# Performance work log

Measured on AMD Instinct MI355X. Metric: run time of the kernel, lower is better.

The kernel has to match this reference:

```python
import math
import functools
import jax
import jax.numpy as jnp
from jax import lax
import numpy as np

D_MODEL = 2048
BATCH = 4
SEQ = 4096
DEPTH = 2

GRID_W = 64
CTX_LEN = 256
CHUNK = 64
CONV_K = 3
N_MOD = 9
N_BRANCH = 3
D_FF = 11 * D_MODEL // 4
SSD_HEAD_DIM = 64
SSD_INNER = D_MODEL // 2
SSD_HEADS = SSD_INNER // SSD_HEAD_DIM
SSD_GROUPS = 4
SSD_HPG = SSD_HEADS // SSD_GROUPS
SSD_STATE = 64
SSD_XBC = SSD_INNER + 2 * SSD_GROUPS * SSD_STATE
ML_WIDTH = D_MODEL // 4
ML_HEADS = 4
ML_HEAD_DIM = ML_WIDTH // ML_HEADS
GLA_WIDTH = D_MODEL // 4
GLA_HEADS = 4
GLA_DV = GLA_WIDTH // GLA_HEADS
GLA_KEY_WIDTH = GLA_WIDTH // 2
GLA_DK = GLA_KEY_WIDTH // GLA_HEADS
GLA_RANK = 16
GLA_TAU = 16.0
DEEPNORM_ALPHA = (2 * DEPTH) ** 0.25
DEEPNORM_BETA = (8 * DEPTH) ** -0.25
EPS = 1e-5
IN_SIZES = (SSD_INNER, SSD_XBC, 2 * SSD_HEADS,
            ML_WIDTH, ML_WIDTH, ML_WIDTH, ML_WIDTH, 4 * ML_HEADS,
            GLA_KEY_WIDTH, GLA_KEY_WIDTH, GLA_WIDTH, GLA_WIDTH, 2 * GLA_RANK,
            N_BRANCH * D_MODEL)
IN_TOTAL = sum(IN_SIZES)


def _split(t, sizes):
    idx = [int(s) for s in np.cumsum(sizes)[:-1]]
    return jnp.split(t, idx, axis=-1)


def _chunks(t):
    return t.reshape(t.shape[0], t.shape[1] // CHUNK, CHUNK, *t.shape[2:])


def _causal_mask():
    return jnp.tril(jnp.ones((CHUNK, CHUNK), dtype=bool))


def layer_norm(x, g, b):
    xf = x.astype(jnp.float32)
    mu = jnp.mean(xf, axis=-1, keepdims=True)
    var = jnp.mean(jnp.square(xf - mu), axis=-1, keepdims=True)
    return ((xf - mu) * lax.rsqrt(var + EPS)).astype(x.dtype) * g + b


def group_norm(y, w, groups, center):
    shp = y.shape
    yf = y.astype(jnp.float32).reshape(*shp[:-1], groups, shp[-1] // groups)
    if center:
        yf = yf - jnp.mean(yf, axis=-1, keepdims=True)
    yf = yf * lax.rsqrt(jnp.mean(jnp.square(yf), axis=-1, keepdims=True) + EPS)
    return yf.reshape(shp).astype(y.dtype) * w


def swiglu(u, w_in, w_out):
    a, g = jnp.split(u @ w_in, 2, axis=-1)
    return (jax.nn.silu(g) * a) @ w_out


def short_conv(u, uc, w, b):
    bsz, T, ch = u.shape
    rows = T // GRID_W
    grid = u.reshape(bsz, rows, GRID_W, ch)
    y = lax.conv_general_dilated(grid, w[:, :, None, :], window_strides=(1, 1), padding='SAME',
                                 dimension_numbers=('NHWC', 'HWIO', 'NHWC'), feature_group_count=ch)
    yc = lax.conv_general_dilated(uc, w[1][:, None, :], window_strides=(1,), padding='SAME',
                                  dimension_numbers=('NWC', 'WIO', 'NWC'), feature_group_count=ch)
    return y.reshape(bsz, T, ch) + b, yc + b


def ssd_chunked(x, dt, bm, cm, state, need_out, a):
    out_dtype = x.dtype
    bsz, T = x.shape[:2]
    x, dt, bm, cm = (_chunks(t.astype(jnp.float32)) for t in (x, dt, bm, cm))
    acum = jnp.cumsum(dt * a, axis=2)
    a_end = acum[:, :, -1]
    w_end = jnp.exp(a_end[:, :, None] - acum) * dt
    s_loc = jnp.einsum('bclgn,bclgh,bclghp->bcghpn', bm, w_end, x)

    def step(h, inp):
        dec, s = inp
        return h * jnp.exp(dec)[..., None, None] + s, h

    h_fin, h_in = lax.scan(step, state, (jnp.moveaxis(a_end, 1, 0), jnp.moveaxis(s_loc, 1, 0)))
    if not need_out:
        return None, h_fin
    h_in = jnp.moveaxis(h_in, 0, 1)
    seg = acum[:, :, :, None] - acum[:, :, None, :]
    decay = jnp.exp(jnp.where(_causal_mask()[:, :, None, None], seg, -jnp.inf))
    cb = jnp.einsum('bclgn,bcsgn->bclsg', cm, bm)
    y = jnp.einsum('bclsg,bclsgh,bcsgh,bcsghp->bclghp', cb, decay, dt, x)
    y = y + jnp.einsum('bclgn,bcghpn,bclgh->bclghp', cm, h_in, jnp.exp(acum))
    return y.reshape(bsz, T, *y.shape[3:]).astype(out_dtype), h_fin


def mlstm_chunked(q, k, v, i_pre, f_pre, state, need_out):
    out_dtype = v.dtype
    bsz, T = v.shape[:2]
    q, k, v, ig, fg = (_chunks(t.astype(jnp.float32)) for t in (q, k, v, i_pre, f_pre))
    q = q * (ML_HEAD_DIM ** -0.5)
    b = jnp.cumsum(jax.nn.log_sigmoid(fg), axis=2)
    b_end = b[:, :, -1]
    a = b_end[:, :, None] - b + ig
    m_loc = jnp.max(a, axis=2)
    w = jnp.exp(a - m_loc[:, :, None])
    c_loc = jnp.einsum('bcjh,bcjhv,bcjhk->bchvk', w, v, k)
    n_loc = jnp.einsum('bcjh,bcjhk->bchk', w, k)

    def step(carry, inp):
        c_st, n_st, m_st = carry
        be, ml, cl, nl = inp
        m_new = jnp.maximum(be + m_st, ml)
        f_old = jnp.exp(be + m_st - m_new)
        f_new = jnp.exp(ml - m_new)
        new = (f_old[..., None, None] * c_st + f_new[..., None, None] * cl,
               f_old[..., None] * n_st + f_new[..., None] * nl,
               m_new)
        return new, carry

    fin, ent = lax.scan(step, state, tuple(jnp.moveaxis(t, 1, 0) for t in (b_end, m_loc, c_loc, n_loc)))
    if not need_out:
        return None, fin
    c_in, n_in, m_in = (jnp.moveaxis(t, 0, 1) for t in ent)
    dmat = b[:, :, :, None, :] - b[:, :, None, :, :] + ig[:, :, None, :, :]
    dmat = jnp.where(_causal_mask()[:, :, None], dmat, -jnp.inf)
    g = b + m_in[:, :, None, :]
    m_t = jnp.maximum(jnp.max(dmat, axis=3), g)
    s = jnp.exp(dmat - m_t[:, :, :, None, :]) * jnp.einsum('bcthk,bcjhk->bctjh', q, k)
    g_w = jnp.exp(g - m_t)
    num = jnp.einsum('bctjh,bcjhv->bcthv', s, v) + g_w[..., None] * jnp.einsum('bcthk,bchvk->bcthv', q, c_in)
    den = jnp.sum(s, axis=3) + g_w * jnp.einsum('bcthk,bchk->bcth', q, n_in)
    h = num / jnp.maximum(jnp.abs(den), jnp.exp(-m_t))[..., None]
    return h.reshape(bsz, T, *h.shape[3:]).astype(out_dtype), fin


def gla_chunked(q, k, v, log_a, state, need_out):
    out_dtype = v.dtype
    bsz, T = v.shape[:2]
    q, k, v, log_a = (_chunks(t.astype(jnp.float32)) for t in (q, k, v, log_a))
    q = q * (GLA_DK ** -0.5)
    b = jnp.cumsum(log_a, axis=2)
    b_end = b[:, :, -1]
    s_loc = jnp.einsum('bcjhk,bcjhv->bchkv', k * jnp.exp(b_end[:, :, None] - b), v)

    def step(s_st, inp):
        be, sl = inp
        return jnp.exp(be)[..., None] * s_st + sl, s_st

    s_fin, s_in = lax.scan(step, state, (jnp.moveaxis(b_end, 1, 0), jnp.moveaxis(s_loc, 1, 0)))
    if not need_out:
        return None, s_fin
    s_in = jnp.moveaxis(s_in, 0, 1)
    q_d = q * jnp.exp(b)
    k_d = k * jnp.exp(-b)
    att = jnp.where(_causal_mask(), jnp.einsum('bcthk,bcjhk->bchtj', q_d, k_d), 0.0)
    o = jnp.einsum('bchtj,bcjhv->bcthv', att, v) + jnp.einsum('bcthk,bchkv->bcthv', q_d, s_in)
    return o.reshape(bsz, T, *o.shape[3:]).astype(out_dtype), s_fin


def bidirectional(fn_f, fn_b, ctx_f, lat_f, ctx_b, lat_b, state0, need_ctx_out):
    rev = lambda ts: tuple(jnp.flip(t, axis=1) for t in ts)
    yc_f, s_f = fn_f(*ctx_f, state0, need_ctx_out)
    yl_f, _ = fn_f(*lat_f, s_f, True)
    yc_b, s_b = fn_b(*rev(ctx_b), state0, need_ctx_out)
    yl_b, _ = fn_b(*rev(lat_b), s_b, True)
    y_lat = yl_f + jnp.flip(yl_b, axis=1)
    y_ctx = (yc_f + jnp.flip(yc_b, axis=1)) if need_ctx_out else None
    return y_lat, y_ctx


def ssd_branch(lat, ctx, need_ctx_out, conv_w, conv_b, dt_bias, a_log, d_skip, norm_w, w_br):
    (z, xbc, dt), (zc, xbcc, dtc) = lat, ctx
    xbc, xbcc = short_conv(xbc, xbcc, conv_w, conv_b)

    def prep(t_xbc, t_dt):
        bsz, T = t_xbc.shape[:2]
        xs, bm, cm = _split(jax.nn.silu(t_xbc), (SSD_INNER, SSD_GROUPS * SSD_STATE, SSD_GROUPS * SSD_STATE))
        dts = jax.nn.softplus(t_dt.reshape(bsz, T, 2, SSD_GROUPS, SSD_HPG).astype(jnp.float32)
                              + dt_bias.reshape(2, SSD_GROUPS, SSD_HPG).astype(jnp.float32))
        return (xs.reshape(bsz, T, SSD_GROUPS, SSD_HPG, SSD_HEAD_DIM),
                bm.reshape(bsz, T, SSD_GROUPS, SSD_STATE),
                cm.reshape(bsz, T, SSD_GROUPS, SSD_STATE),
                dts[:, :, 0], dts[:, :, 1])

    xs, bm, cm, dt_f, dt_b = prep(xbc, dt)
    xsc, bmc, cmc, dtc_f, dtc_b = prep(xbcc, dtc)
    a = -jnp.exp(a_log.astype(jnp.float32)).reshape(2, SSD_GROUPS, SSD_HPG)
    state0 = jnp.zeros((xs.shape[0], SSD_GROUPS, SSD_HPG, SSD_HEAD_DIM, SSD_STATE), jnp.float32)
    y, yc = bidirectional(functools.partial(ssd_chunked, a=a[0]), functools.partial(ssd_chunked, a=a[1]),
                          (xsc, dtc_f, bmc, cmc), (xs, dt_f, bm, cm),
                          (xsc, dtc_b, bmc, cmc), (xs, dt_b, bm, cm), state0, need_ctx_out)

    def finish(yy, xx, zz):
        yy = (yy + d_skip.reshape(SSD_GROUPS, SSD_HPG, 1) * xx).reshape(zz.shape)
        return group_norm(yy * jax.nn.silu(zz), norm_w, SSD_GROUPS, False) @ w_br

    return finish(y, xs, z), (finish(yc, xsc, zc) if need_ctx_out else None)


def mlstm_branch(lat, ctx, need_ctx_out, conv_w, conv_b, gate_b, norm_w, w_br):
    (q, k, v, o, g), (qc, kc, vc, oc, gc) = lat, ctx
    qk, qkc = short_conv(jnp.concatenate([q, k], axis=-1), jnp.concatenate([qc, kc], axis=-1), conv_w, conv_b)

    def prep(t_qk, t_v, t_g):
        bsz, T = t_v.shape[:2]
        hq, hk = jnp.split(jax.nn.silu(t_qk), 2, axis=-1)
        hd = (bsz, T, ML_HEADS, ML_HEAD_DIM)
        gates = t_g.reshape(bsz, T, 2, 2, ML_HEADS) + gate_b
        return hq.reshape(hd), hk.reshape(hd), t_v.reshape(hd), gates

    hq, hk, hv, gt = prep(qk, v, g)
    hqc, hkc, hvc, gtc = prep(qkc, vc, gc)
    bsz = hq.shape[0]
    state0 = (jnp.zeros((bsz, ML_HEADS, ML_HEAD_DIM, ML_HEAD_DIM), jnp.float32),
              jnp.zeros((bsz, ML_HEADS, ML_HEAD_DIM), jnp.float32),
# ... rest of the reference not shown
```

## Files before the change

### kernel.hip

```cpp
#include <hip/hip_runtime.h>
#include <cstdio>
#include <cstdint>

#ifndef MK_PER_PHASE
#define MK_PER_PHASE 0
#endif
#ifndef PROBE
#define PROBE 0
#endif

namespace pg8 {
#define PG8_LAS __attribute__((address_space(3)))
typedef unsigned short bf16_t;
typedef short bf16x8 __attribute__((ext_vector_type(8)));
typedef float f32x4 __attribute__((ext_vector_type(4)));
typedef unsigned u32x4 __attribute__((ext_vector_type(4)));
constexpr int BM = 256, BK = 64, HALF = 128, HTB = HALF * BK * 2, STAGE_BYTES = 8 * HTB, NXCD = 8, WGM = 8;

__host__ __device__ __forceinline__ int lds_byte(int r, int c) { const int st = (r >> 4) * 2 + (c >> 5), rr = r & 15, cc = c & 31, ob = rr * 64 + cc * 2; return st * 1024 + (ob ^ (((ob >> 9) & 1) << 5)); }
__host__ __device__ __forceinline__ void stage_rc(int b, int& R, int& C) { const int st = b / 1024, sb = b % 1024, swz = sb ^ (((sb >> 9) & 1) << 5); R = (st >> 1) * 16 + swz / 64; C = (st & 1) * 32 + (swz % 64) / 2; }
__host__ __device__ __forceinline__ int perm32(int rho) { const int n = rho >> 4, i = rho & 15; return 8 * (i >> 2) + 4 * n + (i & 3); }

struct Unit { int pm, pn; };
struct Gemm { const bf16_t* A; const bf16_t* Bt; int M, N, K, lda, ldb; };
// ... 330 lines not shown
            asm volatile("s_waitcnt vmcnt(0)" ::: "memory");
        } else {
            XB_SPIN(xb_ld(&bar[XB_XGEN(b.x)]) == gen, bar);
            __builtin_amdgcn_fence(__ATOMIC_ACQUIRE, "agent");
            asm volatile("s_waitcnt vmcnt(0)" ::: "memory");
        }
    }
    __syncthreads();
}

struct Args { const float* in[29]; float* out; unsigned char* ws; int ph_lo, ph_hi; };
enum { I_X = 0, I_C, I_CTX, I_CCTX, I_WMOD, I_BMOD, I_LNG, I_LNB, I_FWIN, I_FWOUT, I_WIN, I_MERGEB, I_SCW, I_SCB, I_SDTB, I_SALOG, I_SD, I_SNW,
       I_MCW, I_MCB, I_MGB, I_MNW, I_GW2, I_GB2, I_GNW, I_WBS, I_WBM, I_WBG, I_WOUT };
#define CAS __attribute__((address_space(4)))
struct Frame {
    LAS unsigned char* lds;
    int tid, lane, wave, G, gw, NGW;
    const float* const CAS* in; float* out; unsigned char* ws;
};
__device__ __forceinline__ Frame mkframe(LAS unsigned char* lds) {
    Frame F; F.lds = lds;
    int t = threadIdx.x; asm volatile("" : "+v"(t));
    F.tid = t; F.lane = t & 63; F.wave = __builtin_amdgcn_readfirstlane(t >> 6);
    F.G = gridDim.x; F.gw = blockIdx.x * NWAVES + F.wave; F.NGW = F.G * NWAVES;
    const CAS Args* a = (const CAS Args*)__builtin_amdgcn_kernarg_segment_ptr(); asm volatile("" : "+s"(a));
    F.in = a->in; F.out = a->out; F.ws = a->ws;
    return F;
}
__device__ __forceinline__ float wave_sum(float v) {
#pragma unroll
    for (int o = 1; o < 64; o <<= 1) v += __shfl_xor(v, o);
    return v;
}
__device__ __forceinline__ float half_sum(float v) {
#pragma unroll
    for (int o = 1; o < 32; o <<= 1) v += __shfl_xor(v, o);
    return v;
}

__device__ __forceinline__ void tr_item(const float* W, int ldw, int k0, int c0, int ncols, bf16* WT, int ldt, int r0, LAS float* scr, int lane) {
    const int n_ = lane & 31;
#pragma unroll 8
    for (int i = 0; i < 32; ++i) { const int kk = 2 * i + (lane >> 5); scr[kk * 33 + n_] = (n_ < ncols) ? W[(size_t)(k0 + kk) * ldw + c0 + n_] : 0.f; }
    LDS_WAIT(); asm volatile("" ::: "memory");
    const int c = lane & 7;
#pragma unroll
    for (int j = 0; j < 4; ++j) { const int n = (lane >> 3) + 8 * j; const LAS float* s = scr + (8 * c) * 33 + n;
        v4u o; o.x = pk2(s[0 * 33], s[1 * 33]); o.y = pk2(s[2 * 33], s[3 * 33]); o.z = pk2(s[4 * 33], s[5 * 33]); o.w = pk2(s[6 * 33], s[7 * 33]);
        *(GAS v4u*)(WT + (size_t)(r0 + n) * ldt + k0 + 8 * c) = o; }
    LDS_WAIT(); asm volatile("" ::: "memory");
}
__device__ __forceinline__ void convert_weights(Frame& F, int l) {
    LAS float* scr = (LAS float*)(F.lds + RING_OFF + F.wave * 16384);
    unsigned char* wb = F.ws + WS_WB;
    constexpr int I_FI = (D / 64) * (NFF / 32), I_FO = (DFF / 64) * (D / 32), I_IN = (D / 64) * (NIN / 32), I_BS = (1024 / 64) * (D / 32), I_BM = (512 / 64) * (D / 32), I_O = (D / 64) * (D / 32);
    constexpr int NITEMS = 2 * I_FI + 2 * I_FO + I_IN + I_BS + 2 * I_BM + I_O;
    for (int it = F.gw; it < NITEMS; it += F.NGW) {
        int r = it;
        if (r < 2 * I_FI) { const int f = r / I_FI; r -= f * I_FI; const int kb = r / (NFF / 32), nb = r % (NFF / 32), c0 = 32 * nb;
            const int r0 = c0 < DFF ? 256 * (c0 / 128) + (c0 % 128) : 256 * ((c0 - DFF) / 128) + 128 + ((c0 - DFF) % 128);
            tr_item(F.in[I_FWIN] + (size_t)(l * 2 + f) * D * NFF, NFF, 64 * kb, c0, 32, (bf16*)(wb + WB_FIN) + (size_t)f * NFF * D, D, r0, scr, F.lane); continue; }
        r -= 2 * I_FI;
        if (r < 2 * I_FO) { const int f = r / I_FO; r -= f * I_FO; const int kb = r / (D / 32), nb = r % (D / 32);
            tr_item(F.in[I_FWOUT] + (size_t)(l * 2 + f) * DFF * D, D, 64 * kb, 32 * nb, 32, (bf16*)(wb + WB_FOUT) + (size_t)f * D * DFF, DFF, 32 * nb, scr, F.lane); continue; }
        r -= 2 * I_FO;
        if (r < I_IN) { const int kb = r / (NIN / 32), db = r % (NIN / 32), r0 = 32 * db; int c0 = 0, nc = 32;
            if (r0 < 2560) c0 = r0; else if (r0 < 4608) c0 = r0 - 2560 + 2592; else if (r0 < 6144) c0 = r0 - 4608 + 4656; else if (r0 < NWIDE) c0 = r0 - 6144 + 6224;
            else if (r0 == NWIDE) c0 = 2560; else if (r0 == NWIDE + 32) c0 = 6192; else if (r0 == NWIDE + 64) { c0 = 4640; nc = 16; } else nc = 0;
            tr_item(F.in[I_WIN] + (size_t)l * D * NSRC, NSRC, 64 * kb, c0, nc, (bf16*)(wb + WB_WIN), D, r0, scr, F.lane); continue; }
        r -= I_IN;
        if (r < I_BS) { const int kb = r / (D / 32), nb = r % (D / 32); tr_item(F.in[I_WBS] + (size_t)l * 1024 * D, D, 64 * kb, 32 * nb, 32, (bf16*)(wb + WB_BRS), 1024, 32 * nb, scr, F.lane); continue; }
        r -= I_BS;
        if (r < I_BM) { const int kb = r / (D / 32), nb = r % (D / 32); tr_item(F.in[I_WBM] + (size_t)l * 512 * D, D, 64 * kb, 32 * nb, 32, (bf16*)(wb + WB_BRM), 512, 32 * nb, scr, F.lane); continue; }
        r -= I_BM;
        if (r < I_BM) { const int kb = r / (D / 32), nb = r % (D / 32); tr_item(F.in[I_WBG] + (size_t)l * 512 * D, D, 64 * kb, 32 * nb, 32, (bf16*)(wb + WB_BRG), 512, 32 * nb, scr, F.lane); continue; }
        r -= I_BM;
        { const int kb = r / (D / 32), nb = r % (D / 32); tr_item(F.in[I_WOUT] + (size_t)l * D * D, D, 64 * kb, 32 * nb, 32, (bf16*)(wb + WB_OUT), D, 32 * nb, scr, F.lane); }
    }
}
__device__ __forceinline__ void mod_phase(Frame& F) {
    LAS float* ss = (LAS float*)(F.lds + RING_OFF);
    LAS float* red = (LAS float*)(F.lds + RING_OFF + 40960);
    float* MOD = (float*)(F.ws + WS_MOD);
    for (int i = F.tid; i < 5 * D; i += NWAVES * 64) { const int b = i / D, k = i % D; const float v = b < NB ? F.in[I_C][b * D + k] : F.in[I_CCTX][k]; ss[i] = silu_f(v); }
    __syncthreads();
    const int half = F.lane >> 5, cl = F.lane & 31;
    for (int unit = blockIdx.x; unit < 2 * (NMOD / 128); unit += F.G) {
        const int l = unit / (NMOD / 128), col0 = (unit % (NMOD / 128)) * 128;
        const float* wp = F.in[I_WMOD] + (size_t)l * D * NMOD + col0 + 4 * cl;
        f32x4 a0 = {0.f, 0.f, 0.f, 0.f}, a1 = a0, a2 = a0, a3 = a0, a4 = a0;
#pragma unroll 8
        for (int i = 0; i < 128; ++i) { const int k = 256 * F.wave + 2 * i + half; const f32x4 wv = *(const GAS f32x4*)(wp + (size_t)k * NMOD);
            a0 += ss[k] * wv; a1 += ss[D + k] * wv; a2 += ss[2 * D + k] * wv; a3 += ss[3 * D + k] * wv; a4 += ss[4 * D + k] * wv; }
#pragma unroll
        for (int j = 0; j < 4; ++j) { a0[j] += __shfl_xor(a0[j], 32); a1[j] += __shfl_xor(a1[j], 32); a2[j] += __shfl_xor(a2[j], 32); a3[j] += __shfl_xor(a3[j], 32); a4[j] += __shfl_xor(a4[j], 32); }
        if (F.lane < 32) { LAS f32x4* rp = (LAS f32x4*)(red + F.wave * 640) + cl; rp[0] = a0; rp[32] = a1; rp[64] = a2; rp[96] = a3; rp[128] = a4; }
        __syncthreads();
        for (int o = F.tid; o < 640; o += NWAVES * 64) { const int b = o / 128, cc = o % 128; float s = F.in[I_BMOD][l * NMOD + col0 + cc];
#pragma unroll
            for (int w = 0; w < 8; ++w) s += red[w * 640 + o];
            MOD[(size_t)(l * 5 + b) * NMOD + col0 + cc] = s; }
        __syncthreads();
    }
}
__device__ __forceinline__ void modulate_rows(Frame& F, int l, int k, int rows) {
    const float* MOD = (const float*)(F.ws + WS_MOD); bf16* U = (bf16*)(F.ws + WS_U);
    for (int r = F.gw; r < rows; r += F.NGW) {
        const int b = r < ML ? r / SEQ : NB;
        const float* hp = r < ML ? F.in[I_X] + (size_t)r * D : F.in[I_CTX] + (size_t)(r - ML) * D;
        const float* mA = MOD + (size_t)(l * 5 + b) * NMOD + (3 * k + 1) * D; const float* mB = MOD + (size_t)(l * 5 + b) * NMOD + (3 * k) * D;
#pragma unroll
        for (int j = 0; j < 8; ++j) { const int c = 4 * F.lane + 256 * j; const f32x4 h = *(const GAS f32x4*)(hp + c), a = *(const GAS f32x4*)(mA + c), bb = *(const GAS f32x4*)(mB + c);
            const f32x4 u = h * (1.0f + a) + bb; v2u w; w.x = pk2(u[0], u[1]); w.y = pk2(u[2], u[3]); *(GAS v2u*)(U + (size_t)r * D + c) = w; }
    }
}
__device__ __forceinline__ void ln_rows(Frame& F, int l, int k, float gate_scale, bool hin_input, int ln_idx, int lnx, int kn, bool write_u, bool final_out, int rows) {
    const float* MOD = (const float*)(F.ws + WS_MOD); bf16* U = (bf16*)(F.ws + WS_U); const bf16* Y = (const bf16*)(F.ws + WS_Y); float* H = (float*)(F.ws + WS_H);
    const float* lg = F.in[I_LNG] + (size_t)(l * 3 + ln_idx) * D; const float* lb = F.in[I_LNB] + (size_t)(l * 3 + ln_idx) * D;
    for (int r = F.gw; r < rows; r += F.NGW) {
        const int b = r < ML ? r / SEQ : NB;
        const float* hp = hin_input ? (r < ML ? F.in[I_X] + (size_t)r * D : F.in[I_CTX] + (size_t)(r - ML) * D) : H + (size_t)r * D;
        const float* mg = MOD + (size_t)(l * 5 + b) * NMOD + (3 * k + 2) * D;
        f32x4 t[8]; float s = 0.f;
#pragma unroll
        for (int j = 0; j < 8; ++j) { const int c = 4 * F.lane + 256 * j; const f32x4 h = *(const GAS f32x4*)(hp + c), g = *(const GAS f32x4*)(mg + c); const v2u yw = *(const GAS v2u*)(Y + (size_t)r * D + c);
            f32x4 y; y[0] = bflo(yw.x); y[1] = bfhi(yw.x); y[2] = bflo(yw.y); y[3] = bfhi(yw.y);
            t[j] = ALPHA * h + (gate_scale * g) * y; s += (t[j][0] + t[j][1]) + (t[j][2] + t[j][3]); }
        const float mean = wave_sum(s) * (1.f / D); float s2 = 0.f;
#pragma unroll
        for (int j = 0; j < 8; ++j) { t[j] = t[j] - mean; s2 += (t[j][0] * t[j][0] + t[j][1] * t[j][1]) + (t[j][2] * t[j][2] + t[j][3] * t[j][3]); }
        const float rstd = 1.f / sqrtf(wave_sum(s2) * (1.f / D) + EPS);
        const float* mA = MOD + (size_t)(lnx * 5 + b) * NMOD + (3 * kn + 1) * D; const float* mB = MOD + (size_t)(lnx * 5 + b) * NMOD + (3 * kn) * D;
#pragma unroll
        for (int j = 0; j < 8; ++j) { const int c = 4 * F.lane + 256 * j; const f32x4 g = *(const GAS f32x4*)(lg + c), be = *(const GAS f32x4*)(lb + c);
            const f32x4 o = t[j] * rstd * g + be;
            if (final_out) { if (r < ML) *(GAS f32x4*)(F.out + (size_t)r * D + c) = o; }
            else *(GAS f32x4*)(H + (size_t)r * D + c) = o;
            if (write_u) { const f32x4 a = *(const GAS f32x4*)(mA + c), bb = *(const GAS f32x4*)(mB + c); const f32x4 u = o * (1.0f + a) + bb;
                v2u w; w.x = pk2(u[0], u[1]); w.y = pk2(u[2], u[3]); *(GAS v2u*)(U + (size_t)r * D + c) = w; } }
    }
}
__device__ __forceinline__ void prep_phase(Frame& F, int l) {
    const bf16* P = (const bf16*)(F.ws + WS_BIG); bf16* CV = (bf16*)(F.ws + WS_CV); const float* PN = (const float*)(F.ws + WS_PN);
    const int gt = blockIdx.x * (NWAVES * 64) + F.tid, NT = F.G * NWAVES * 64;
    for (int it = gt; it < M * (CVW / 8); it += NT) {
        const int r = it / (CVW / 8), ch0 = (it % (CVW / 8)) * 8;
        const float* w9; const float* bs; int wst;
        if (ch0 < 1536) { w9 = F.in[I_SCW] + (size_t)l * 9 * 1536 + ch0; bs = F.in[I_SCB] + l * 1536 + ch0; wst = 1536; }
        else { w9 = F.in[I_MCW] + (size_t)l * 9 * 1024 + (ch0 - 1536); bs = F.in[I_MCB] + l * 1024 + (ch0 - 1536); wst = 1024; }
        f32x4 a0 = *(const GAS f32x4*)bs, a1 = *(const GAS f32x4*)(bs + 4);
        const bf16* pin = P + (size_t)r * NWIDE + PC_XBC + ch0;
        if (r < ML) { const int t = r % SEQ, gr = t >> 6, gc = t & 63;
#pragma unroll
            for (int dr = -1; dr <= 1; ++dr)
#pragma unroll
                for (int dc = -1; dc <= 1; ++dc) { if (gr + dr < 0 || gr + dr > 63 || gc + dc < 0 || gc + dc > 63) continue;
                    const v4u xv = *(const GAS v4u*)(pin + (ptrdiff_t)(dr * 64 + dc) * NWIDE); const float* wp = w9 + ((dr + 1) * 3 + (dc + 1)) * wst; const f32x4 w0 = *(const GAS f32x4*)wp, w1 = *(const GAS f32x4*)(wp + 4);
                    a0[0] += bflo(xv.x) * w0[0]; a0[1] += bfhi(xv.x) * w0[1]; a0[2] += bflo(xv.y) * w0[2]; a0[3] += bfhi(xv.y) * w0[3];
                    a1[0] += bflo(xv.z) * w1[0]; a1[1] += bfhi(xv.z) * w1[1]; a1[2] += bflo(xv.w) * w1[2]; a1[3] += bfhi(xv.w) * w1[3]; }
        } else { const int t = (r - ML) % CTXL;
#pragma unroll
            for (int dc = -1; dc <= 1; ++dc) { if (t + dc < 0 || t + dc >= CTXL) continue;
                const v4u xv = *(const GAS v4u*)(pin + (ptrdiff_t)dc * NWIDE); const float* wp = w9 + (3 + (dc + 1)) * wst; const f32x4 w0 = *(const GAS f32x4*)wp, w1 = *(const GAS f32x4*)(wp + 4);
                a0[0] += bflo(xv.x) * w0[0]; a0[1] += bfhi(xv.x) * w0[1]; a0[2] += bflo(xv.y) * w0[2]; a0[3] += bfhi(xv.y) * w0[3];
                a1[0] += bflo(xv.z) * w1[0]; a1[1] += bfhi(xv.z) * w1[1]; a1[2] += bflo(xv.w) * w1[2]; a1[3] += bfhi(xv.w) * w1[3]; }
        }
        v4u o; o.x = pk2(silu_f(a0[0]), silu_f(a0[1])); o.y = pk2(silu_f(a0[2]), silu_f(a0[3])); o.z = pk2(silu_f(a1[0]), silu_f(a1[1])); o.w = pk2(silu_f(a1[2]), silu_f(a1[3]));
        *(GAS v4u*)(CV + (size_t)r * CVW + ch0) = o;
    }
    float* DT = (float*)(F.ws + WS_DT); float* DA = (float*)(F.ws + WS_DA); float* MLG = (float*)(F.ws + WS_MLG); float* GD = (float*)(F.ws + WS_GD);
    for (int r = blockIdx.x; r < M; r += F.G) {
        const float* pn = PN + (size_t)r * 256;
        { const int d = F.tid >> 8, j = F.tid & 255; const float* w2 = F.in[I_GW2] + (size_t)(l * 2 + d) * 16 * 256 + j; float z = F.in[I_GB2][(l * 2 + d) * 256 + j];
#pragma unroll
            for (int q = 0; q < 16; ++q) z += pn[32 + d * 16 + q] * w2[q * 256];
            const float ls = fminf(z, 0.f) - log1pf(__expf(-fabsf(z)));
            GD[(size_t)r * 512 + F.tid] = ls * (1.0f / 16.0f); }
        if (F.tid < 32) { const float dt = softplus_f(pn[F.tid] + F.in[I_SDTB][l * 32 + F.tid]); const float a = -__expf(F.in[I_SALOG][l * 32 + F.tid]);
            DT[(size_t)r * 32 + F.tid] = dt; DA[(size_t)r * 32 + F.tid] = __expf(dt * a); }
        else if (F.tid < 48) { const int i = F.tid - 32; const float g = pn[64 + i] + F.in[I_MGB][l * 16 + i];
            MLG[(size_t)r * 16 + i] = ((i >> 2) & 1) ? (fminf(g, 0.f) - log1pf(__expf(-fabsf(g)))) : g; }
    }
}
typedef float f32x16 __attribute__((ext_vector_type(16)));
typedef short bf16x8v __attribute__((ext_vector_type(8)));
__device__ __forceinline__ void unpack8(const v4u w, float (&o)[8]) { o[0] = bflo(w.x); o[1] = bfhi(w.x); o[2] = bflo(w.y); o[3] = bfhi(w.y); o[4] = bflo(w.z); o[5] = bfhi(w.z); o[6] = bflo(w.w); o[7] = bfhi(w.w); }
template <int KS> __device__ __forceinline__ void mma_tile(f32x16& acc, const LAS unsigned char* A, int sa, int rA, const LAS unsigned char* B, int sb, int rB, int r, int h) {
#pragma unroll
    for (int s = 0; s < KS; ++s) { const int kb = (16 * s + 8 * h) * 2;
        const bf16x8v a = *(const LAS bf16x8v*)(A + (rA + r) * sa + kb), b = *(const LAS bf16x8v*)(B + (rB + r) * sb + kb);
        acc = __builtin_amdgcn_mfma_f32_32x32x16_bf16(a, b, acc, 0, 0, 0); }
}
__device__ __forceinline__ void store_tile_T(const f32x16& acc, LAS unsigned char* img, int stride, int row0, int k0, int r, int h) {
#pragma unroll
    for (int g = 0; g < 4; ++g) { v2u w; w.x = pk2(acc[4 * g], acc[4 * g + 1]); w.y = pk2(acc[4 * g + 2], acc[4 * g + 3]);
        *(LAS v2u*)(img + (row0 + r) * stride + (k0 + 8 * g + 4 * h) * 2) = w; }
}
__device__ __forceinline__ float wave_incl_scan(float v, int lane) {
#pragma unroll
    for (int o = 1; o < 64; o <<= 1) { const float t = __shfl_up(v, o); if (lane >= o) v += t; }
    return v;
}
__device__ __forceinline__ int scan_chunk_row0(int b, int d, int c) {
    if (c < CTXL / 64) return ML + b * CTXL + 64 * (d ? CTXL / 64 - 1 - c : c);
    const int lc = c - CTXL / 64; return b * SEQ + 64 * (d ? SEQ / 64 - 1 - lc : lc);
}
template <int KIND> __device__ __forceinline__ void scan_chunked(Frame& F, int l, int task) {
    constexpr int DK = KIND == 1 ? 128 : 64, NVT = KIND == 0 ? 2 : (KIND == 1 ? 5 : 4), DVR = KIND == 0 ? 64 : 128, NKT = DK / 32;
    constexpr int NST = NKT * NVT, NOT = 2 * NVT, ST_PW = (NST + 7) / 8, OT_PW = (NOT + 7) / 8;
    constexpr int SQ = (DK + 8) * 2, SJ = 144;
    constexpr int O_QA = 0, O_KA = O_QA + 64 * SQ, O_VT = O_KA + 64 * SQ, O_KET = O_VT + NVT * 32 * SJ, O_AIM = O_KET + DK * SJ, O_STI = O_AIM + 64 * SJ, O_TAB = O_STI + NVT * 32 * SQ;
    constexpr int O_BC = O_TAB + 2048;
    static_assert(O_TAB + 2048 + (KIND == 2 ? 16384 + 2048 : 0) <= RING_BYTES, "scan LDS");
    LAS unsigned char* L = F.lds;
    LAS float* T1 = (LAS float*)(L + O_TAB); LAS float* T2 = T1 + 64; LAS float* T3 = T2 + 64; LAS float* ET = T3 + 64; LAS float* EJ = ET + 64; LAS float* DEC = EJ + 64;
    LAS float* BC = (LAS float*)(L + O_BC); LAS float* TOT = BC + 4096;
    int tid_ = F.tid; asm volatile("" : "+v"(tid_));
    const int tid = tid_, lane = tid & 63, w = __builtin_amdgcn_readfirstlane(tid >> 6), r = lane & 31, h = lane >> 5;
    int b, d, hd;
    if (KIND == 0) { b = task >> 5; d = (task >> 4) & 1; hd = task & 15; } else { b = task >> 3; d = (task >> 2) & 1; hd = task & 3; }
    const bf16* CV = (const bf16*)(F.ws + WS_CV); const bf16* P = (const bf16*)(F.ws + WS_BIG);
    float* YS = (float*)(F.ws + WS_YS) + (size_t)d * M * D; float* DEN = (float*)(F.ws + WS_DEN) + (size_t)d * M * 4;
    const bf16 *qsrc, *ksrc, *vsrc; int qpitch, vpitch, ycol;
    if (KIND == 0) { qsrc = CV + 1280 + (hd >> 2) * 64; ksrc = CV + 1024 + (hd >> 2) * 64; vsrc = CV + hd * 64; qpitch = CVW; vpitch = CVW; ycol = hd * 64; }
    else if (KIND == 1) { qsrc = CV + 1536 + hd * 128; ksrc = CV + 2048 + hd * 128; vsrc = P + PC_MV + hd * 128; qpitch = CVW; vpitch = NWIDE; ycol = 1024 + hd * 128; }
    else { qsrc = P + PC_GQ + hd * 64; ksrc = P + PC_GK + hd * 64; vsrc = P + PC_GV + hd * 128; qpitch = NWIDE; vpitch = NWIDE; ycol = 1536 + hd * 128; }
    const float* sc1; float aneg = 0.f;
    if (KIND == 0) { sc1 = (const float*)(F.ws + WS_DT) + d * 16 + hd; aneg = -__expf(F.in[I_SALOG][l * 32 + d * 16 + hd]); }
    else sc1 = (const float*)(F.ws + WS_MLG) + d * 8 + hd;
    const float* gdsrc = (const float*)(F.ws + WS_GD) + d * 256 + hd * 64;
    const int pr = tid & 31, grp = tid >> 5;
    const bool isq = (DK == 128) || grp < 8;
    const int qkg = (DK == 128) ? grp : (grp & 7);
    const bool hasv = (DVR == 128) || grp < 8;
    int sti[ST_PW], oti[OT_PW];
#pragma unroll
    for (int s = 0; s < ST_PW; ++s) { const int i = (KIND == 0) ? (w >= 4 ? w - 4 : NST) : (w + 8 * s); sti[s] = (i < NST) ? i : -1; }
#pragma unroll
    for (int s = 0; s < OT_PW; ++s) { const int i = (KIND == 0) ? (w < 4 ? w : NOT) : (w + 8 * s); oti[s] = (i < NOT) ? i : -1; }
    const int p1i = (KIND == 1) ? (w >= 4 ? w - 4 : -1) : (w < 4 ? w : -1);
    f32x16 st[ST_PW];
#pragma unroll
    for (int s = 0; s < ST_PW; ++s)
#pragma unroll
        for (int i = 0; i < 16; ++i) st[s][i] = 0.f;
    for (int i = tid; i < NVT * 32 * SQ / 4; i += NWAVES * 64) ((LAS unsigned*)(L + O_STI))[i] = 0u;
    if (KIND == 1) for (int i = tid; i < 32 * SJ / 4; i += NWAVES * 64) ((LAS unsigned*)(L + O_VT + 128 * SJ))[i] = (i < SJ / 4) ? 0x3f803f80u : 0u;
    v4u rq[2], rk[2], rv[2]; float rs1 = 0.f, rs2 = 0.f; f32x4 rg[4];
    constexpr int NCH = (CTXL + SEQ) / 64;
#define SCAN_PREFETCH(ROW0) do { const size_t r0_ = (size_t)((ROW0) + 2 * pr), r1_ = r0_ + 1; \
        if (DK == 128) { rq[0] = *(const GAS v4u*)(qsrc + r0_ * qpitch + 8 * qkg); rq[1] = *(const GAS v4u*)(qsrc + r1_ * qpitch + 8 * qkg); rk[0] = *(const GAS v4u*)(ksrc + r0_ * qpitch + 8 * qkg); rk[1] = *(const GAS v4u*)(ksrc + r1_ * qpitch + 8 * qkg); } \
        else { const bf16* sp_ = isq ? qsrc : ksrc; rq[0] = *(const GAS v4u*)(sp_ + r0_ * qpitch + 8 * qkg); rq[1] = *(const GAS v4u*)(sp_ + r1_ * qpitch + 8 * qkg); } \
        if (hasv) { rv[0] = *(const GAS v4u*)(vsrc + r0_ * vpitch + 8 * grp); rv[1] = *(const GAS v4u*)(vsrc + r1_ * vpitch + 8 * grp); } \
        if (KIND != 2) { if (w == 0) { rs1 = sc1[(size_t)((ROW0) + lane) * (KIND == 0 ? 32 : 16)]; if (KIND == 1) rs2 = sc1[(size_t)((ROW0) + lane) * 16 + 4]; } } \
        else if (grp < 8) { rg[0] = *(const GAS f32x4*)(gdsrc + r0_ * 512 + 8 * grp); rg[1] = *(const GAS f32x4*)(gdsrc + r0_ * 512 + 8 * grp + 4); rg[2] = *(const GAS f32x4*)(gdsrc + r1_ * 512 + 8 * grp); rg[3] = *(const GAS f32x4*)(gdsrc + r1_ * 512 + 8 * grp + 4); } \
    } while (0)
    SCAN_PREFETCH(scan_chunk_row0(b, d, 0));
    __syncthreads();
    for (int c = 0; c < NCH; ++c) {
        const int row0 = scan_chunk_row0(b, d, c);
        if (KIND != 2) {
            if (w == 0) {
                constexpr float L2E = 1.4426950408889634f;
                const float lg = (KIND == 0) ? rs1 * aneg : rs2;
                const float inc = wave_incl_scan(lg, lane), tot = __shfl(inc, 63);
                const float cs = d ? (tot - inc + lg) : inc;
                const float ii = (KIND == 1) ? rs1 : 0.f;
                T1[lane] = cs * L2E; T2[lane] = (cs - ii) * L2E; T3[lane] = (KIND == 0) ? rs1 : 1.f;
                ET[lane] = __expf(cs); EJ[lane] = __expf(tot - cs + ii) * ((KIND == 0) ? rs1 : 1.f);
                if (lane == 0) DEC[0] = __expf(tot);
            }
        } else {
            if (grp < 8) { *(LAS f32x4*)(BC + (2 * pr) * 64 + 8 * grp) = rg[0]; *(LAS f32x4*)(BC + (2 * pr) * 64 + 8 * grp + 4) = rg[1]; *(LAS f32x4*)(BC + (2 * pr + 1) * 64 + 8 * grp) = rg[2]; *(LAS f32x4*)(BC + (2 * pr + 1) * 64 + 8 * grp + 4) = rg[3]; }
        }
        __syncthreads();
        if (KIND == 2) {
            const int k = tid & 63, sg = tid >> 6; float v[8]; float run = 0.f;
#pragma unroll
            for (int i = 0; i < 8; ++i) { const int j = d ? 7 - i : i; run += BC[(8 * sg + j) * 64 + k]; v[j] = run; }
            TOT[sg * 64 + k] = run;
            __syncthreads();
            float off = 0.f, tot = 0.f;
#pragma unroll
            for (int s2 = 0; s2 < 8; ++s2) { const float t = TOT[s2 * 64 + k]; tot += t; if (d ? (s2 > sg) : (s2 < sg)) off += t; }
#pragma unroll
            for (int i = 0; i < 8; ++i) BC[(8 * sg + i) * 64 + k] = v[i] + off;
            if (sg == 0) { DEC[k] = __expf(tot); T1[k] = tot; }
            __syncthreads();
        }
        {
            const int t0 = 2 * pr, t1 = t0 + 1;
            float a0[8], a1[8];
            if (DK == 128) {
                unpack8(rq[0], a0); unpack8(rq[1], a1); const float qs = 0.08838834764831845f;
                v4u o0, o1; o0.x = pk2(a0[0] * qs, a0[1] * qs); o0.y = pk2(a0[2] * qs, a0[3] * qs); o0.z = pk2(a0[4] * qs, a0[5] * qs); o0.w = pk2(a0[6] * qs, a0[7] * qs);
                o1.x = pk2(a1[0] * qs, a1[1] * qs); o1.y = pk2(a1[2] * qs, a1[3] * qs); o1.z = pk2(a1[4] * qs, a1[5] * qs); o1.w = pk2(a1[6] * qs, a1[7] * qs);
                *(LAS v4u*)(L + O_QA + t0 * SQ + 16 * qkg) = o0; *(LAS v4u*)(L + O_QA + t1 * SQ + 16 * qkg) = o1;
                *(LAS v4u*)(L + O_KA + t0 * SQ + 16 * qkg) = rk[0]; *(LAS v4u*)(L + O_KA + t1 * SQ + 16 * qkg) = rk[1];
                unpack8(rk[0], a0); unpack8(rk[1], a1); const float e0 = EJ[t0], e1 = EJ[t1];
#pragma unroll
                for (int e = 0; e < 8; ++e) *(LAS unsigned*)(L + O_KET + (8 * qkg + e) * SJ + 4 * pr) = pk2(a0[e] * e0, a1[e] * e1);
            } else if (KIND == 0) {
                if (isq) { *(LAS v4u*)(L + O_QA + t0 * SQ + 16 * qkg) = rq[0]; *(LAS v4u*)(L + O_QA + t1 * SQ + 16 * qkg) = rq[1]; }
                else { *(LAS v4u*)(L + O_KA + t0 * SQ + 16 * qkg) = rq[0]; *(LAS v4u*)(L + O_KA + t1 * SQ + 16 * qkg) = rq[1];
                    unpack8(rq[0], a0); unpack8(rq[1], a1); const float e0 = EJ[t0], e1 = EJ[t1];
#pragma unroll
                    for (int e = 0; e < 8; ++e) *(LAS unsigned*)(L + O_KET + (8 * qkg + e) * SJ + 4 * pr) = pk2(a0[e] * e0, a1[e] * e1); }
            } else {
                unpack8(rq[0], a0); unpack8(rq[1], a1);
                float c0[8], c1[8];
                { const f32x4 x0 = *(const LAS f32x4*)(BC + t0 * 64 + 8 * qkg), x1 = *(const LAS f32x4*)(BC + t0 * 64 + 8 * qkg + 4), y0 = *(const LAS f32x4*)(BC + t1 * 64 + 8 * qkg), y1 = *(const LAS f32x4*)(BC + t1 * 64 + 8 * qkg + 4);
#pragma unroll
                  for (int e = 0; e < 4; ++e) { c0[e] = x0[e]; c0[4 + e] = x1[e]; c1[e] = y0[e]; c1[4 + e] = y1[e]; } }
                if (isq) { float q0[8], q1[8];
#pragma unroll
                    for (int e = 0; e < 8; ++e) { q0[e] = a0[e] * 0.125f * __expf(c0[e]); q1[e] = a1[e] * 0.125f * __expf(c1[e]); }
                    v4u o0, o1; o0.x = pk2(q0[0], q0[1]); o0.y = pk2(q0[2], q0[3]); o0.z = pk2(q0[4], q0[5]); o0.w = pk2(q0[6], q0[7]); o1.x = pk2(q1[0], q1[1]); o1.y = pk2(q1[2], q1[3]); o1.z = pk2(q1[4], q1[5]); o1.w = pk2(q1[6], q1[7]);
                    *(LAS v4u*)(L + O_QA + t0 * SQ + 16 * qkg) = o0; *(LAS v4u*)(L + O_QA + t1 * SQ + 16 * qkg) = o1;
                } else { float k0[8], k1[8];
#pragma unroll
                    for (int e = 0; e < 8; ++e) { k0[e] = a0[e] * __expf(-c0[e]); k1[e] = a1[e] * __expf(-c1[e]); }
                    v4u o0, o1; o0.x = pk2(k0[0], k0[1]); o0.y = pk2(k0[2], k0[3]); o0.z = pk2(k0[4], k0[5]); o0.w = pk2(k0[6], k0[7]); o1.x = pk2(k1[0], k1[1]); o1.y = pk2(k1[2], k1[3]); o1.z = pk2(k1[4], k1[5]); o1.w = pk2(k1[6], k1[7]);
                    *(LAS v4u*)(L + O_KA + t0 * SQ + 16 * qkg) = o0; *(LAS v4u*)(L + O_KA + t1 * SQ + 16 * qkg) = o1;
#pragma unroll
                    for (int e = 0; e < 8; ++e) { const float te = T1[8 * qkg + e]; *(LAS unsigned*)(L + O_KET + (8 * qkg + e) * SJ + 4 * pr) = pk2(a0[e] * __expf(te - c0[e]), a1[e] * __expf(te - c1[e])); } }
            }
            if (hasv) { unpack8(rv[0], a0); unpack8(rv[1], a1);
#pragma unroll
                for (int e = 0; e < 8; ++e) *(LAS unsigned*)(L + O_VT + (8 * grp + e) * SJ + 4 * pr) = pk2(a0[e], a1[e]); }
        }
        if (c + 1 < NCH) SCAN_PREFETCH(scan_chunk_row0(b, d, c + 1));
        __syncthreads();
#pragma unroll
        for (int s = 0; s < ST_PW; ++s) if (sti[s] >= 0) { const int kt = sti[s] % NKT, vt = sti[s] / NKT;
            if (KIND == 2) {
#pragma unroll
                for (int g = 0; g < 4; ++g) { const f32x4 dv = *(const LAS f32x4*)(DEC + 32 * kt + 8 * g + 4 * h);
#pragma unroll
                    for (int e = 0; e < 4; ++e) st[s][4 * g + e] *= dv[e]; }
            } else { const float dv = DEC[0];
#pragma unroll
                for (int i = 0; i < 16; ++i) st[s][i] *= dv; }
            mma_tile<4>(st[s], L + O_KET, SJ, 32 * kt, L + O_VT, SJ, 32 * vt, r, h); }
        if (p1i >= 0) { const int jt = p1i & 1, tt = p1i >> 1;
            f32x16 a;
#pragma unroll
            for (int i = 0; i < 16; ++i) a[i] = 0.f;
            mma_tile<DK / 16>(a, L + O_KA, SQ, 32 * jt, L + O_QA, SQ, 32 * tt, r, h);
            const int t = 32 * tt + r; const float t1v = (KIND == 2) ? 0.f : T1[t];
#pragma unroll
            for (int g = 0; g < 4; ++g) { const int jb = 32 * jt + 8 * g + 4 * h;
                f32x4 t2 = {0.f, 0.f, 0.f, 0.f}, t3 = {1.f, 1.f, 1.f, 1.f};
                if (KIND != 2) { t2 = *(const LAS f32x4*)(T2 + jb); if (KIND == 0) t3 = *(const LAS f32x4*)(T3 + jb); }
#pragma unroll
                for (int e = 0; e < 4; ++e) { const int j = jb + e; const bool keep = d ? (j >= t) : (j <= t);
                    const float wv = (KIND == 2) ? 1.f : __builtin_amdgcn_exp2f(t1v - t2[e]) * t3[e];
                    a[4 * g + e] = keep ? a[4 * g + e] * wv : 0.f; } }
            store_tile_T(a, L + O_AIM, SJ, 32 * tt, 32 * jt, r, h); }
        __syncthreads();
#pragma unroll
        for (int s = 0; s < OT_PW; ++s) if (oti[s] >= 0) { const int tt = oti[s] & 1, vt = oti[s] >> 1;
            f32x16 o1, o2;
#pragma unroll
            for (int i = 0; i < 16; ++i) { o1[i] = 0.f; o2[i] = 0.f; }
            mma_tile<4>(o1, L + O_AIM, SJ, 32 * tt, L + O_VT, SJ, 32 * vt, r, h);
            mma_tile<DK / 16>(o2, L + O_QA, SQ, 32 * tt, L + O_STI, SQ, 32 * vt, r, h);
#pragma unroll
            for (int g = 0; g < 4; ++g) { f32x4 ev = {1.f, 1.f, 1.f, 1.f}; if (KIND != 2) ev = *(const LAS f32x4*)(ET + 32 * tt + 8 * g + 4 * h);
#pragma unroll
                for (int e = 0; e < 4; ++e) { const int t = 32 * tt + 8 * g + 4 * h + e; const float o = o1[4 * g + e] + ev[e] * o2[4 * g + e];
                    if (KIND == 1 && vt == 4) { if (r == 0) DEN[(size_t)(row0 + t) * 4 + hd] = o; }
                    else YS[(size_t)(row0 + t) * D + ycol + 32 * vt + r] = o; } } }
        __syncthreads();
#pragma unroll
        for (int s = 0; s < ST_PW; ++s) if (sti[s] >= 0) { const int kt = sti[s] % NKT, vt = sti[s] / NKT; store_tile_T(st[s], L + O_STI, SQ, 32 * vt, 32 * kt, r, h); }
    }
#undef SCAN_PREFETCH
    __syncthreads();
}
__device__ __forceinline__ void scan_phase(Frame& F, int l) {
    for (int t = blockIdx.x; t < 192; t += F.G) {
        if (t < 128) scan_chunked<0>(F, l, t); else if (t < 160) scan_chunked<1>(F, l, t - 128); else scan_chunked<2>(F, l, t - 160);
    }
}
__device__ __forceinline__ void finish_phase(Frame& F, int l, int rows) {
    const bf16* P = (const bf16*)(F.ws + WS_BIG); const bf16* CV = (const bf16*)(F.ws + WS_CV); const float* Y0 = (const float*)(F.ws + WS_YS); const float* Y1 = Y0 + (size_t)M * D; bf16* ABR = (bf16*)(F.ws + WS_U);
    const float* DEN0 = (const float*)(F.ws + WS_DEN); const float* DEN1 = DEN0 + (size_t)M * 4;
    const float* dsk = F.in[I_SD] + l * 16; const float* snw = F.in[I_SNW] + l * 1024; const float* mnw = F.in[I_MNW] + l * 512; const float* gnw = F.in[I_GNW] + l * 512;
    for (int r = F.gw; r < rows; r += F.NGW) {
#pragma unroll
        for (int j = 0; j < 4; ++j) { const int c = 256 * j + 4 * F.lane; const f32x4 ya = *(const GAS f32x4*)(Y0 + (size_t)r * D + c), yb = *(const GAS f32x4*)(Y1 + (size_t)r * D + c);
            const v2u xw = *(const GAS v2u*)(CV + (size_t)r * CVW + c), zw = *(const GAS v2u*)(P + (size_t)r * NWIDE + PC_Z + c); const float ds = dsk[c >> 6];
            f32x4 y; y[0] = (ya[0] + yb[0] + ds * bflo(xw.x)) * silu_f(bflo(zw.x)); y[1] = (ya[1] + yb[1] + ds * bfhi(xw.x)) * silu_f(bfhi(zw.x));
            y[2] = (ya[2] + yb[2] + ds * bflo(xw.y)) * silu_f(bflo(zw.y)); y[3] = (ya[3] + yb[3] + ds * bfhi(xw.y)) * silu_f(bfhi(zw.y));
            const float ssq = wave_sum((y[0] * y[0] + y[1] * y[1]) + (y[2] * y[2] + y[3] * y[3])); const float rs = 1.f / sqrtf(ssq * (1.f / 256.f) + EPS);
            const f32x4 w = *(const GAS f32x4*)(snw + c); v2u o; o.x = pk2(y[0] * rs * w[0], y[1] * rs * w[1]); o.y = pk2(y[2] * rs * w[2], y[3] * rs * w[3]);
            *(GAS v2u*)(ABR + (size_t)r * D + c) = o; }
#pragma unroll
        for (int j = 0; j < 4; ++j) { const int cl = 256 * (j & 1) + 4 * F.lane, c = (j < 2 ? 1024 : 1536) + cl;
            const f32x4 ya = *(const GAS f32x4*)(Y0 + (size_t)r * D + c), yb = *(const GAS f32x4*)(Y1 + (size_t)r * D + c);
            const v2u gw = *(const GAS v2u*)(P + (size_t)r * NWIDE + (j < 2 ? PC_MO : PC_GR) + cl);
            f32x4 y = ya + yb;
            if (j < 2) { const int hd_ = cl >> 7; const float d0 = fmaxf(fabsf(DEN0[(size_t)r * 4 + hd_]), 1.0f), d1 = fmaxf(fabsf(DEN1[(size_t)r * 4 + hd_]), 1.0f); y = ya / d0 + yb / d1; }
            if (j < 2) { y[0] *= sigm_f(bflo(gw.x)); y[1] *= sigm_f(bfhi(gw.x)); y[2] *= sigm_f(bflo(gw.y)); y[3] *= sigm_f(bfhi(gw.y)); }
            const float mean = half_sum((y[0] + y[1]) + (y[2] + y[3])) * (1.f / 128.f); y = y - mean;
            const float var = half_sum((y[0] * y[0] + y[1] * y[1]) + (y[2] * y[2] + y[3] * y[3])) * (1.f / 128.f); const float rs = 1.f / sqrtf(var + EPS);
            const f32x4 w = *(const GAS f32x4*)((j < 2 ? mnw : gnw) + cl); y = y * rs * w;
            if (j >= 2) { y[0] *= silu_f(bflo(gw.x)); y[1] *= silu_f(bfhi(gw.x)); y[2] *= silu_f(bflo(gw.y)); y[3] *= silu_f(bfhi(gw.y)); }
            v2u o; o.x = pk2(y[0], y[1]); o.y = pk2(y[2], y[3]); *(GAS v2u*)(ABR + (size_t)r * D + c) = o; }
    }
}

constexpr int PH_PER_LAYER = 13, N_PHASES = 2 + PH_PER_LAYER * DEPTH;
__global__ void __launch_bounds__(NWAVES * 64, 2) mk_fwd(Args args) {
    extern __shared__ __attribute__((aligned(16))) unsigned char lds_[];
    LAS unsigned char* lds = (LAS unsigned char*)lds_;
    volatile LAS unsigned* MISC = (volatile LAS unsigned*)(lds + MISC_OFF);
    for (int u = threadIdx.x; u < (LDS_BYTES - LDSCTL_OFF) / 4; u += NWAVES * 64) ((LAS unsigned*)(lds + LDSCTL_OFF))[u] = 0u;
    __syncthreads();
    XcdBarrier bar; bar.bar = (unsigned*)(args.ws + WS_CTL) + CW_BAR; bar.x = 0; bar.st = nullptr;
    if (!MK_PER_PHASE) bar = xcd_barrier_post((unsigned*)(args.ws + WS_CTL) + CW_BAR, MISC + 8);
    const int lo = args.ph_lo, hi = args.ph_hi;
#define IN(k) (lo <= (k) && (k) < hi)
#define SEAM(k) do { if (IN(k) && IN((k) + 1)) xcd_barrier(bar); } while (0)
#define GEMM_CALL(EPI, Aptr, Bptr, Mr, Nn, Kk, LDA, LDB, ...) do { pg8::Gemm g{Aptr, Bptr, Mr, Nn, Kk, LDA, LDB}; pg8::StaticOrder S; S.init(Mr, Nn, F.G, (int)blockIdx.x); EPI E{__VA_ARGS__}; \
        pg8::gemm_phase<EPI, pg8::StaticOrder, PG8_ALIGN, PG8_SP2>(F.lds + RING_OFF, g, S, E); } while (0)
#define REP(bit) for (int rep_ = 0; rep_ < ((PROBE & (bit)) ? 2 : 1); ++rep_)
#define WSP(T, off) ((T*)(F.ws + (off)))

    if (IN(0)) { REP(8) { Frame F = mkframe(lds); mod_phase(F); convert_weights(F, 0); } } SEAM(0);
    if (IN(1)) { Frame F = mkframe(lds); modulate_rows(F, 0, 0, M); } SEAM(1);
    for (int l = 0; l < DEPTH; ++l) {
        const int pb = 2 + PH_PER_LAYER * l;
        const bool lastl = (l == DEPTH - 1);
        const int Mtail = lastl ? ML : M;
        if (IN(pb + 0)) REP(2) { Frame F = mkframe(lds); GEMM_CALL(pg8::EpiSwiGLU, WSP(bf16, WS_U), WSP(bf16, WS_WB + WB_FIN), M, NFF, D, D, D, WSP(bf16, WS_BIG), DFF); } SEAM(pb + 0);
        if (IN(pb + 1)) REP(2) { Frame F = mkframe(lds); GEMM_CALL(pg8::EpiBf16, WSP(bf16, WS_BIG), WSP(bf16, WS_WB + WB_FOUT), M, D, DFF, DFF, DFF, WSP(bf16, WS_Y), D); } SEAM(pb + 1);
        if (IN(pb + 2)) { Frame F = mkframe(lds); ln_rows(F, l, 0, 0.5f, l == 0, 0, l, 1, true, false, M); } SEAM(pb + 2);
        if (IN(pb + 3)) REP(2) { Frame F = mkframe(lds); GEMM_CALL(pg8::EpiInProj, WSP(bf16, WS_U), WSP(bf16, WS_WB + WB_WIN), M, NIN, D, D, D, WSP(bf16, WS_BIG), NWIDE, WSP(float, WS_PN), NWIDE / 256); } SEAM(pb + 3);
        if (IN(pb + 4)) REP(4) { Frame F = mkframe(lds); prep_phase(F, l); } SEAM(pb + 4);
        if (IN(pb + 5)) REP(1) { Frame F = mkframe(lds); scan_phase(F, l); } SEAM(pb + 5);
        if (IN(pb + 6)) REP(4) { Frame F = mkframe(lds); finish_phase(F, l, Mtail); } SEAM(pb + 6);
        if (IN(pb + 7)) REP(2) {
            { Frame F = mkframe(lds); const float* mb = F.in[I_MERGEB] + (size_t)l * 3 * D;
              GEMM_CALL(pg8::EpiBranch<0>, WSP(bf16, WS_U), WSP(bf16, WS_WB + WB_BRS), Mtail, D, 1024, D, 1024, WSP(bf16, WS_BIG) + PC_GATE, NWIDE, mb, WSP(float, WS_YS), WSP(bf16, WS_CV), D); }
            { Frame F = mkframe(lds); const float* mb = F.in[I_MERGEB] + (size_t)l * 3 * D + D;
              GEMM_CALL(pg8::EpiBranch<1>, WSP(bf16, WS_U) + 1024, WSP(bf16, WS_WB + WB_BRM), Mtail, D, 512, D, 512, WSP(bf16, WS_BIG) + PC_GATE + D, NWIDE, mb, WSP(float, WS_YS), WSP(bf16, WS_CV), D); }
            { Frame F = mkframe(lds); const float* mb = F.in[I_MERGEB] + (size_t)l * 3 * D + 2 * D;
              GEMM_CALL(pg8::EpiBranch<2>, WSP(bf16, WS_U) + 1536, WSP(bf16, WS_WB + WB_BRG), Mtail, D, 512, D, 512, WSP(bf16, WS_BIG) + PC_GATE + 2 * D, NWIDE, mb, WSP(float, WS_YS), WSP(bf16, WS_CV), D); }
        } SEAM(pb + 7);
        if (IN(pb + 8)) REP(2) { Frame F = mkframe(lds); GEMM_CALL(pg8::EpiBf16, WSP(bf16, WS_CV), WSP(bf16, WS_WB + WB_OUT), Mtail, D, D, D, D, WSP(bf16, WS_Y), D); } SEAM(pb + 8);
        if (IN(pb + 9)) { Frame F = mkframe(lds); ln_rows(F, l, 1, 1.0f, false, 1, l, 2, true, false, Mtail); } SEAM(pb + 9);
        if (IN(pb + 10)) REP(2) { Frame F = mkframe(lds); GEMM_CALL(pg8::EpiSwiGLU, WSP(bf16, WS_U), WSP(bf16, WS_WB + WB_FIN) + (size_t)NFF * D, Mtail, NFF, D, D, D, WSP(bf16, WS_BIG), DFF); } SEAM(pb + 10);
        if (IN(pb + 11)) REP(2) { Frame F = mkframe(lds); GEMM_CALL(pg8::EpiBf16, WSP(bf16, WS_BIG), WSP(bf16, WS_WB + WB_FOUT) + (size_t)D * DFF, Mtail, D, DFF, DFF, DFF, WSP(bf16, WS_Y), D); } SEAM(pb + 11);
        if (IN(pb + 12)) { Frame F = mkframe(lds); ln_rows(F, l, 2, 0.5f, false, 2, lastl ? l : l + 1, 0, !lastl, lastl, Mtail);
            if (!lastl) REP(8) convert_weights(F, l + 1); } SEAM(pb + 12);
    }
#undef IN
#undef SEAM
}

// ... 27 lines not shown
```

Before: 9.548 ms.

## Use LDS-only barriers in scan and flatten gate/dt prep loop across grid

Replaces __syncthreads in the chunked scan with a barrier that waits only on LDS/scalar counters (lgkmcnt), so outstanding global prefetch loads and stores are no longer drained at every barrier. The dt/gate preparation loop is flattened over all grid threads with vectorized loads of the low-rank inputs, and the unused DA output is dropped. An extra barrier is added at the start of mod_phase. This risks races if any barrier-protected data actually depended on global memory completion, and assumes DA is consumed nowhere else.

```diff
diff --git a/kernel.hip b/kernel.hip
--- a/kernel.hip
+++ b/kernel.hip
@@ -436,6 +436,7 @@
     LAS float* ss = (LAS float*)(F.lds + RING_OFF);
     LAS float* red = (LAS float*)(F.lds + RING_OFF + 40960);
     float* MOD = (float*)(F.ws + WS_MOD);
+    __syncthreads();
     for (int i = F.tid; i < 5 * D; i += NWAVES * 64) { const int b = i / D, k = i % D; const float v = b < NB ? F.in[I_C][b * D + k] : F.in[I_CCTX][k]; ss[i] = silu_f(v); }
     __syncthreads();
     const int half = F.lane >> 5, cl = F.lane & 31;
@@ -523,19 +524,22 @@
         *(GAS v4u*)(CV + (size_t)r * CVW + ch0) = o;
     }
     float* DT = (float*)(F.ws + WS_DT); float* DA = (float*)(F.ws + WS_DA); float* MLG = (float*)(F.ws + WS_MLG); float* GD = (float*)(F.ws + WS_GD);
-    for (int r = blockIdx.x; r < M; r += F.G) {
+    for (int it = gt; it < M * 512; it += NT) {
+        const int r = it >> 9, c = it & 511;
         const float* pn = PN + (size_t)r * 256;
-        { const int d = F.tid >> 8, j = F.tid & 255; const float* w2 = F.in[I_GW2] + (size_t)(l * 2 + d) * 16 * 256 + j; float z = F.in[I_GB2][(l * 2 + d) * 256 + j];
-#pragma unroll
-            for (int q = 0; q < 16; ++q) z += pn[32 + d * 16 + q] * w2[q * 256];
-            const float ls = fminf(z, 0.f) - log1pf(__expf(-fabsf(z)));
-            GD[(size_t)r * 512 + F.tid] = ls * (1.0f / 16.0f); }
-        if (F.tid < 32) { const float dt = softplus_f(pn[F.tid] + F.in[I_SDTB][l * 32 + F.tid]); const float a = -__expf(F.in[I_SALOG][l * 32 + F.tid]);
-            DT[(size_t)r * 32 + F.tid] = dt; DA[(size_t)r * 32 + F.tid] = __expf(dt * a); }
-        else if (F.tid < 48) { const int i = F.tid - 32; const float g = pn[64 + i] + F.in[I_MGB][l * 16 + i];
+        { const int d = c >> 8, j = c & 255; const float* w2 = F.in[I_GW2] + (size_t)(l * 2 + d) * 16 * 256 + j; float z = F.in[I_GB2][(l * 2 + d) * 256 + j];
+          const f32x4 l0 = *(const GAS f32x4*)(pn + 32 + d * 16), l1 = *(const GAS f32x4*)(pn + 36 + d * 16), l2 = *(const GAS f32x4*)(pn + 40 + d * 16), l3 = *(const GAS f32x4*)(pn + 44 + d * 16);
+#pragma unroll
+          for (int q = 0; q < 4; ++q) { z += l0[q] * w2[q * 256]; z += l1[q] * w2[(4 + q) * 256]; z += l2[q] * w2[(8 + q) * 256]; z += l3[q] * w2[(12 + q) * 256]; }
+          const float ls = fminf(z, 0.f) - log1pf(__expf(-fabsf(z)));
+          GD[(size_t)r * 512 + c] = ls * (1.0f / 16.0f); }
+        if (c < 32) { const float dt = softplus_f(pn[c] + F.in[I_SDTB][l * 32 + c]); DT[(size_t)r * 32 + c] = dt; }
+        else if (c < 48) { const int i = c - 32; const float g = pn[64 + i] + F.in[I_MGB][l * 16 + i];
             MLG[(size_t)r * 16 + i] = ((i >> 2) & 1) ? (fminf(g, 0.f) - log1pf(__expf(-fabsf(g)))) : g; }
     }
-}
+    (void)DA;
+}
+#define LBAR() do { asm volatile("s_waitcnt lgkmcnt(0)" ::: "memory"); __builtin_amdgcn_s_barrier(); asm volatile("" ::: "memory"); } while (0)
 typedef float f32x16 __attribute__((ext_vector_type(16)));
 typedef short bf16x8v __attribute__((ext_vector_type(8)));
 __device__ __forceinline__ void unpack8(const v4u w, float (&o)[8]) { o[0] = bflo(w.x); o[1] = bfhi(w.x); o[2] = bflo(w.y); o[3] = bfhi(w.y); o[4] = bflo(w.z); o[5] = bfhi(w.z); o[6] = bflo(w.w); o[7] = bfhi(w.w); }
@@ -610,7 +614,7 @@
         else if (grp < 8) { rg[0] = *(const GAS f32x4*)(gdsrc + r0_ * 512 + 8 * grp); rg[1] = *(const GAS f32x4*)(gdsrc + r0_ * 512 + 8 * grp + 4); rg[2] = *(const GAS f32x4*)(gdsrc + r1_ * 512 + 8 * grp); rg[3] = *(const GAS f32x4*)(gdsrc + r1_ * 512 + 8 * grp + 4); } \
     } while (0)
     SCAN_PREFETCH(scan_chunk_row0(b, d, 0));
-    __syncthreads();
+    LBAR();
     for (int c = 0; c < NCH; ++c) {
         const int row0 = scan_chunk_row0(b, d, c);
         if (KIND != 2) {
@@ -627,20 +631,20 @@
         } else {
             if (grp < 8) { *(LAS f32x4*)(BC + (2 * pr) * 64 + 8 * grp) = rg[0]; *(LAS f32x4*)(BC + (2 * pr) * 64 + 8 * grp + 4) = rg[1]; *(LAS f32x4*)(BC + (2 * pr + 1) * 64 + 8 * grp) = rg[2]; *(LAS f32x4*)(BC + (2 * pr + 1) * 64 + 8 * grp + 4) = rg[3]; }
         }
-        __syncthreads();
+        LBAR();
         if (KIND == 2) {
             const int k = tid & 63, sg = tid >> 6; float v[8]; float run = 0.f;
 #pragma unroll
             for (int i = 0; i < 8; ++i) { const int j = d ? 7 - i : i; run += BC[(8 * sg + j) * 64 + k]; v[j] = run; }
             TOT[sg * 64 + k] = run;
-            __syncthreads();
+            LBAR();
             float off = 0.f, tot = 0.f;
 #pragma unroll
             for (int s2 = 0; s2 < 8; ++s2) { const float t = TOT[s2 * 64 + k]; tot += t; if (d ? (s2 > sg) : (s2 < sg)) off += t; }
 #pragma unroll
             for (int i = 0; i < 8; ++i) BC[(8 * sg + i) * 64 + k] = v[i] + off;
             if (sg == 0) { DEC[k] = __expf(tot); T1[k] = tot; }
-            __syncthreads();
+            LBAR();
         }
         {
             const int t0 = 2 * pr, t1 = t0 + 1;
@@ -684,7 +688,7 @@
                 for (int e = 0; e < 8; ++e) *(LAS unsigned*)(L + O_VT + (8 * grp + e) * SJ + 4 * pr) = pk2(a0[e], a1[e]); }
         }
         if (c + 1 < NCH) SCAN_PREFETCH(scan_chunk_row0(b, d, c + 1));
-        __syncthreads();
+        LBAR();
 #pragma unroll
         for (int s = 0; s < ST_PW; ++s) if (sti[s] >= 0) { const int kt = sti[s] % NKT, vt = sti[s] / NKT;
             if (KIND == 2) {
@@ -711,7 +715,7 @@
                     const float wv = (KIND == 2) ? 1.f : __builtin_amdgcn_exp2f(t1v - t2[e]) * t3[e];
                     a[4 * g + e] = keep ? a[4 * g + e] * wv : 0.f; } }
             store_tile_T(a, L + O_AIM, SJ, 32 * tt, 32 * jt, r, h); }
-        __syncthreads();
+        LBAR();
 #pragma unroll
         for (int s = 0; s < OT_PW; ++s) if (oti[s] >= 0) { const int tt = oti[s] & 1, vt = oti[s] >> 1;
             f32x16 o1, o2;
@@ -725,12 +729,12 @@
                 for (int e = 0; e < 4; ++e) { const int t = 32 * tt + 8 * g + 4 * h + e; const float o = o1[4 * g + e] + ev[e] * o2[4 * g + e];
                     if (KIND == 1 && vt == 4) { if (r == 0) DEN[(size_t)(row0 + t) * 4 + hd] = o; }
                     else YS[(size_t)(row0 + t) * D + ycol + 32 * vt + r] = o; } } }
-        __syncthreads();
+        LBAR();
 #pragma unroll
         for (int s = 0; s < ST_PW; ++s) if (sti[s] >= 0) { const int kt = sti[s] % NKT, vt = sti[s] / NKT; store_tile_T(st[s], L + O_STI, SQ, 32 * vt, 32 * kt, r, h); }
     }
 #undef SCAN_PREFETCH
-    __syncthreads();
+    LBAR();
 }
 __device__ __forceinline__ void scan_phase(Frame& F, int l) {
     for (int t = blockIdx.x; t < 192; t += F.G) {
```

Result: no change. 9.508 ms (-0.4%).
